# Kernel optimization log

Hardware: AMD Instinct MI355X
Metric: run time of the kernel (lower is better)

Reference implementation:

```python
import jax, jax.numpy as jnp
from jax import lax
import numpy as np

D_MODEL = 1024
BATCH = 2
SEQ = 16384
DEPTH = 4

EPS = 1e-6
NEG_INF = -1e30
FORCE = 1e4
HEAD_DIM = 64
D_MIX = D_MODEL
GDN_HEADS = D_MIX // 4 // HEAD_DIM
GDN_WIDTH = GDN_HEADS * HEAD_DIM
GDN_CONV = 4
GDN_CHUNK = 64
NSA_HEADS = D_MIX // 2 // HEAD_DIM
NSA_WIDTH = NSA_HEADS * HEAD_DIM
NSA_KV_HEADS = 2
NSA_GROUP = NSA_HEADS // NSA_KV_HEADS
NSA_KV_WIDTH = NSA_KV_HEADS * HEAD_DIM
CMP_STRIDE = 16
CMP_LEN = 2 * CMP_STRIDE
SLC_BLOCK = 64
N_SELECT = 16
WINDOW = 512
Q_BLOCK = 128
CONV_WIDTH = D_MIX - GDN_WIDTH - NSA_WIDTH
CONV_K = 3
ROPE_THETA = 500000.0
ROT_DIM = HEAD_DIM // 4
D_FF = ((8 * D_MODEL + 3 * 256 - 1) // (3 * 256)) * 256
IN_SIZES = (GDN_WIDTH, GDN_WIDTH, GDN_WIDTH, GDN_WIDTH, GDN_HEADS, GDN_HEADS,
            NSA_WIDTH, NSA_KV_WIDTH, NSA_KV_WIDTH, NSA_KV_WIDTH, NSA_KV_WIDTH, NSA_KV_WIDTH, NSA_KV_WIDTH,
            3 * NSA_HEADS, CONV_WIDTH, CONV_WIDTH, CONV_WIDTH)
D_IN = sum(IN_SIZES)


def rms_norm(x, gain):
    xf = x.astype(jnp.float32)
    y = xf * lax.rsqrt(jnp.mean(xf * xf, axis=-1, keepdims=True) + EPS)
    return (y * gain.astype(jnp.float32)).astype(x.dtype)


def l2_norm(x):
    return x * lax.rsqrt(jnp.sum(x * x, axis=-1, keepdims=True) + EPS)


def causal_depthwise_conv(x, w):
    k = w.shape[0]
    return lax.conv_general_dilated(x, w[:, None, :].astype(x.dtype), window_strides=(1,),
                                    padding=[(k - 1, 0)], dimension_numbers=("NWC", "WIO", "NWC"),
                                    feature_group_count=x.shape[-1])


def rope_tables(positions):
    inv = jnp.float32(ROPE_THETA) ** (-jnp.arange(0, ROT_DIM, 2, dtype=jnp.float32) / ROT_DIM)
    ang = positions.astype(jnp.float32)[..., None] * inv
    return jnp.cos(ang), jnp.sin(ang)


def apply_partial_rope(x, cos, sin):
    extra = x.ndim - 3
    shp = cos.shape[:2] + (1,) * extra + cos.shape[-1:]
    c, s = cos.reshape(shp), sin.reshape(shp)
    half = ROT_DIM // 2
    x1 = x[..., :half].astype(jnp.float32)
    x2 = x[..., half:ROT_DIM].astype(jnp.float32)
    rot = jnp.concatenate([x1 * c - x2 * s, x2 * c + x1 * s], axis=-1).astype(x.dtype)
    return jnp.concatenate([rot, x[..., ROT_DIM:]], axis=-1)


def masked_softmax(scores, mask):
    s = jnp.where(mask, scores.astype(jnp.float32), NEG_INF)
    return jnp.where(mask, jax.nn.softmax(s, axis=-1), 0.0)


def gated_delta_rule(q, k, v, g, beta):
    b, T, h, dk = q.shape
    dv = v.shape[-1]
    n = T // GDN_CHUNK
    q = l2_norm(q.astype(jnp.float32)) * (dk ** -0.5)
    k = l2_norm(k.astype(jnp.float32))
    v = v.astype(jnp.float32)

    def chunks(t):
        return t.reshape(b, n, GDN_CHUNK, h, t.shape[-1]).transpose(0, 3, 1, 2, 4)

    qc, kc, vc = chunks(q), chunks(k), chunks(v)
    gc = g.astype(jnp.float32).reshape(b, n, GDN_CHUNK, h).transpose(0, 3, 1, 2)
    bc = beta.astype(jnp.float32).reshape(b, n, GDN_CHUNK, h).transpose(0, 3, 1, 2)
    gcum = jnp.cumsum(gc, axis=-1)
    tril = jnp.tril(jnp.ones((GDN_CHUNK, GDN_CHUNK), dtype=bool))
    strict = jnp.tril(jnp.ones((GDN_CHUNK, GDN_CHUNK), dtype=bool), -1)
    diff = gcum[..., :, None] - gcum[..., None, :]
    decay = jnp.where(tril, jnp.exp(jnp.where(tril, diff, 0.0)), 0.0)
    kb = kc * bc[..., None]
    a = jnp.where(strict, jnp.einsum("bhncd,bhnsd->bhncs", kb, kc) * decay, 0.0)
    ia = a + jnp.eye(GDN_CHUNK, dtype=jnp.float32)
    rhs = jnp.concatenate([vc * bc[..., None], kb * jnp.exp(gcum)[..., None]], axis=-1)
    sol = lax.linalg.triangular_solve(ia, rhs, left_side=True, lower=True, unit_diagonal=True)
    u, w = sol[..., :dv], sol[..., dv:]
    qk = jnp.where(tril, jnp.einsum("bhncd,bhnsd->bhncs", qc, kc) * decay, 0.0)
    q_dec = qc * jnp.exp(gcum)[..., None]
    k_dec = kc * jnp.exp(gcum[..., -1:] - gcum)[..., None]
    g_last = jnp.exp(gcum[..., -1])

    def step(state, xs):
        u_i, w_i, qd_i, kd_i, qk_i, gl_i = xs
        v_new = u_i - w_i @ state
        o_i = qd_i @ state + qk_i @ v_new
        state = state * gl_i[..., None, None] + jnp.einsum("bhck,bhcv->bhkv", kd_i, v_new)
        return state, o_i

    xs = tuple(jnp.moveaxis(t, 2, 0) for t in (u, w, q_dec, k_dec, qk, g_last))
    s0 = jnp.zeros((b, h, dk, dv), jnp.float32)
    _, o = lax.scan(step, s0, xs)
    return o.transpose(1, 0, 3, 2, 4).reshape(b, T, h, dv)


def compress_blocks(t, pe, w1, w2):
    b, T, g, d = t.shape
    nb = T // CMP_STRIDE
    blk = t.reshape(b, nb, CMP_STRIDE, g, d)
    win = jnp.concatenate([blk[:, :-1], blk[:, 1:]], axis=2) + pe[:, None, :].astype(t.dtype)
    flat = win.transpose(0, 1, 3, 2, 4).reshape(b, nb - 1, g, CMP_LEN * d)
    return jax.nn.gelu(flat @ w1) @ w2


def nsa_attention(q, k_cmp, v_cmp, k_slc, v_slc, k_win, v_win, gate_logits, cos, sin,
                  q_gain, k_gain, cmp_pe, cmp_w1, cmp_w2):
    b, T = q.shape[:2]
    G, R, dh = NSA_KV_HEADS, NSA_GROUP, HEAD_DIM
    kv = lambda t: t.reshape(b, T, G, dh)
    qn = rms_norm(q.reshape(b, T, G, R, dh), q_gain)
    qr = apply_partial_rope(qn, cos, sin)
    kc = rms_norm(compress_blocks(kv(k_cmp), cmp_pe[0], cmp_w1[0], cmp_w2[0]), k_gain[0])
    vc = compress_blocks(kv(v_cmp), cmp_pe[1], cmp_w1[1], cmp_w2[1])
    ks = apply_partial_rope(rms_norm(kv(k_slc), k_gain[1]), cos, sin)
    kw = apply_partial_rope(rms_norm(kv(k_win), k_gain[2]), cos, sin)
    nslc = T // SLC_BLOCK
    n_sel = min(N_SELECT, nslc)
    ks_blk = ks.reshape(b, nslc, SLC_BLOCK, G, dh).transpose(0, 3, 1, 2, 4)
    vs_blk = kv(v_slc).reshape(b, nslc, SLC_BLOCK, G, dh).transpose(0, 3, 1, 2, 4)
    pad = ((0, 0), (WINDOW, 0), (0, 0), (0, 0))
    kw_pad, vw_pad = jnp.pad(kw, pad), jnp.pad(kv(v_win), pad)
    gates = jax.nn.sigmoid(gate_logits.astype(jnp.float32)).reshape(b, T, G, R, 3)
    nc = kc.shape[1]
    cmp_end = jnp.arange(nc) * CMP_STRIDE + CMP_LEN - 1
    ratio = SLC_BLOCK // CMP_STRIDE
    frac = jnp.minimum(CMP_LEN, SLC_BLOCK - CMP_STRIDE * jnp.arange(ratio)).astype(jnp.float32) / CMP_LEN
    scale = dh ** -0.5
    b_ix = jnp.arange(b)[:, None, None, None]
    g_ix = jnp.arange(G)[None, :, None, None]

    def block(i):
        s = i * Q_BLOCK
        tq = s + jnp.arange(Q_BLOCK)
        q_n = lax.dynamic_slice_in_dim(qn, s, Q_BLOCK, 1)
        q_r = lax.dynamic_slice_in_dim(qr, s, Q_BLOCK, 1)
        gt = lax.dynamic_slice_in_dim(gates, s, Q_BLOCK, 1)
        cmask = cmp_end[None, :] <= tq[:, None]
        p_c = masked_softmax(jnp.einsum("bqgrd,bcgd->bgrqc", q_n, kc) * scale, cmask)
        o_c = jnp.einsum("bgrqc,bcgd->bqgrd", p_c.astype(vc.dtype), vc)
        imp = jnp.pad(p_c.sum(axis=2), ((0, 0), (0, 0), (0, 0), (0, 1))).reshape(b, G, Q_BLOCK, nslc, ratio)
        own, spill = imp @ frac, imp @ (1.0 - frac)
        slc = own + jnp.pad(spill[..., :-1], ((0, 0), (0, 0), (0, 0), (1, 0)))
        cur = (tq // SLC_BLOCK)[:, None]
        j = jnp.arange(nslc)[None, :]
        forced = (j == 0) | (j == cur) | (j == cur - 1)
        score = jnp.where(forced, FORCE, jnp.where(j <= cur, slc, -FORCE))
        _, idx = lax.top_k(score, n_sel)
        k_g = ks_blk[b_ix, g_ix, idx].reshape(b, G, Q_BLOCK, n_sel * SLC_BLOCK, dh)
        v_g = vs_blk[b_ix, g_ix, idx].reshape(b, G, Q_BLOCK, n_sel * SLC_BLOCK, dh)
        kpos = (idx[..., None] * SLC_BLOCK + jnp.arange(SLC_BLOCK)).reshape(b, G, Q_BLOCK, -1)
        smask = (kpos <= tq[:, None])[:, :, None]
        p_s = masked_softmax(jnp.einsum("bqgrd,bgqkd->bgrqk", q_r, k_g) * scale, smask)
        o_s = jnp.einsum("bgrqk,bgqkd->bqgrd", p_s.astype(v_g.dtype), v_g)
        kb = lax.dynamic_slice_in_dim(kw_pad, s, Q_BLOCK + WINDOW, 1)
        vb = lax.dynamic_slice_in_dim(vw_pad, s, Q_BLOCK + WINDOW, 1)
        kpos_w = s - WINDOW + jnp.arange(Q_BLOCK + WINDOW)
        dist = tq[:, None] - kpos_w[None, :]
        wmask = (dist >= 0) & (dist < WINDOW) & (kpos_w >= 0)[None, :]
        p_w = masked_softmax(jnp.einsum("bqgrd,bkgd->bgrqk", q_r, kb) * scale, wmask)
        o_w = jnp.einsum("bgrqk,bkgd->bqgrd", p_w.astype(vb.dtype), vb)
        return (gt[..., 0:1] * o_c + gt[..., 1:2] * o_s + gt[..., 2:3] * o_w).astype(q.dtype)

    out = lax.map(block, jnp.arange(T // Q_BLOCK))
    return out.transpose(1, 0, 2, 3, 4, 5).reshape(b, T, NSA_WIDTH)


def setup_inputs(seed: int = 0) -> dict:
    key = jax.random.key(seed)
    ks = jax.random.split(key, 20)
    f32 = jnp.float32
    nrm = lambda k, shp, sc: jax.random.normal(k, shp, f32) * sc
    gain = lambda k, shp: 1.0 + 0.02 * jax.random.normal(k, shp, f32)
    dt = jnp.exp(jax.random.uniform(ks[5], (DEPTH, GDN_HEADS), f32) * (jnp.log(0.1) - jnp.log(0.001)) + jnp.log(0.001))
    return {
        "x": nrm(ks[0], (BATCH, SEQ, D_MODEL), 1.0),
        "positions": jnp.tile(jnp.arange(SEQ, dtype=jnp.int32)[None, :], (BATCH, 1)),
        "attn_norm": gain(ks[1], (DEPTH, D_MODEL)),
        "w_in": nrm(ks[2], (DEPTH, D_MODEL, D_IN), D_MODEL ** -0.5),
        "gdn_conv_w": nrm(ks[3], (DEPTH, GDN_CONV, 3 * GDN_WIDTH), GDN_CONV ** -0.5),
        "gdn_a_log": jnp.log(jax.random.uniform(ks[4], (DEPTH, GDN_HEADS), f32, 1.0, 16.0)),
        "gdn_dt_bias": dt + jnp.log(-jnp.expm1(-dt)),
        "gdn_norm": gain(ks[6], (DEPTH, HEAD_DIM)),
        "nsa_q_norm": gain(ks[7], (DEPTH, HEAD_DIM)),
        "nsa_k_norm": gain(ks[8], (DEPTH, 3, HEAD_DIM)),
        "nsa_cmp_pe": nrm(ks[9], (DEPTH, 2, CMP_LEN, HEAD_DIM), 0.1),
        "nsa_cmp_w1": nrm(ks[10], (DEPTH, 2, CMP_LEN * HEAD_DIM, HEAD_DIM), (CMP_LEN * HEAD_DIM) ** -0.5),
        "nsa_cmp_w2": nrm(ks[11], (DEPTH, 2, HEAD_DIM, HEAD_DIM), HEAD_DIM ** -0.5),
        "conv_w": nrm(ks[12], (DEPTH, CONV_K, CONV_WIDTH), CONV_K ** -0.5),
        "w_out": nrm(ks[13], (DEPTH, D_MIX, D_MODEL), D_MIX ** -0.5),
        "ffn_norm": gain(ks[14], (DEPTH, D_MODEL)),
        "w_gate_up": nrm(ks[15], (DEPTH, D_MODEL, 2 * D_FF), D_MODEL ** -0.5),
        "w_down": nrm(ks[16], (DEPTH, D_FF, D_MODEL), D_FF ** -0.5),
    }


def reference(x, positions, attn_norm, w_in, gdn_conv_w, gdn_a_log, gdn_dt_bias, gdn_norm,
# ... rest of the reference not shown
```

## Files before the change

### kernel.hip

```cpp
#include <hip/hip_runtime.h>
#include <hip/hip_cooperative_groups.h>
#include <cstdio>
#include <cstring>
namespace cg = cooperative_groups;

#ifndef ZTEST
#define ZTEST 0
#endif
typedef unsigned short u16;
typedef unsigned int u32;
typedef __attribute__((ext_vector_type(8))) short bf16x8;
typedef __attribute__((ext_vector_type(4))) short bf16x4;
typedef __attribute__((ext_vector_type(4))) float f32x4;

constexpr int NB = 2, T = 16384, NTOK = NB * T, DM = 1024, DFF = 2816, DEPTH = 4;
constexpr int PJ = 3072;
constexpr int C_GQ = 0, C_GK = 256, C_GV = 512, C_GZ = 768, C_NQ = 1024, C_KCMP = 1536, C_VCMP = 1664,
              C_KSLC = 1792, C_VSLC = 1920, C_KWIN = 2048, C_VWIN = 2176, C_CB = 2304, C_CC = 2560, C_CX = 2816;
constexpr size_t MiB = 1ull << 20;
constexpr size_t OFF_H = 0, OFF_PROJ = 64 * MiB, OFF_SMALL = 256 * MiB, OFF_W = 260 * MiB, OFF_GDN = 288 * MiB,
                 OFF_OG = 384 * MiB, OFF_OC = 416 * MiB, OFF_VT = 480 * MiB, OFF_KC = 496 * MiB, OFF_SEL = 497 * MiB,
                 OFF_ROPE = 499 * MiB, OFF_GL = 501 * MiB, OFF_CNT = 501 * MiB + 65536;
constexpr size_t W_IN = 0, W_OUT = 6553600, W_GU = 8650752, W_DOWN = 20185088, W_C1 = 25952256, W_C2 = 26476544;
constexpr int CHUNK_B = 49152;
constexpr float SC2 = 0.125f * 1.4426950408889634f;

struct Params {
  const float* x_in; const int* positions; const float* attn_norm; const float* w_in; const float* gdn_conv_w;
  const float* gdn_a_log; const float* gdn_dt_bias; const float* gdn_norm; const float* nsa_q_norm;
  const float* nsa_k_norm; const float* cmp_pe; const float* cmp_w1; const float* cmp_w2; const float* conv_w;
  const float* w_out; const float* ffn_norm; const float* w_gate_up; const float* w_down;
  float* out; char* ws;
};


__device__ __forceinline__ int otid() { int t = threadIdx.x; asm volatile("" : "+v"(t)); return t; }
__device__ __forceinline__ int obid() { int t = blockIdx.x; asm volatile("" : "+s"(t)); return t; }
typedef const __attribute__((address_space(4))) Params* KP;
__device__ __forceinline__ KP kargs() {
  KP k = (KP)__builtin_amdgcn_kernarg_segment_ptr();
  asm volatile("" : "+s"(k));
  return k;
}

typedef __bf16 bf2_t __attribute__((ext_vector_type(2)));
typedef float f2_t __attribute__((ext_vector_type(2)));
__device__ __forceinline__ u32 pack2(float a, float b) {
  f2_t v = {a, b};
  bf2_t r = __builtin_convertvector(v, bf2_t);
  return __builtin_bit_cast(u32, r);
}
__device__ __forceinline__ u16 f2bf(float f) { return (u16)(pack2(f, 0.f) & 0xffffu); }
__device__ __forceinline__ float bf2f(u16 h) { return __uint_as_float(((u32)h) << 16); }
__device__ __forceinline__ float wave_sum(float v) {
#pragma unroll
  for (int o = 32; o; o >>= 1) v += __shfl_xor(v, o);
  return v;
}
__device__ __forceinline__ float sigmoidf_(float x) { return 1.f / (1.f + __expf(-x)); }
__device__ __forceinline__ f32x4 mfma16(bf16x8 a, bf16x8 b, f32x4 c) {
  return __builtin_amdgcn_mfma_f32_16x16x32_bf16(a, b, c, 0, 0, 0);
}
__device__ __forceinline__ bf16x8 pack8(f32x4 a, f32x4 b) {
  union { bf16x8 v; u32 u[4]; } r;
  r.u[0] = pack2(a[0], a[1]); r.u[1] = pack2(a[2], a[3]);
  r.u[2] = pack2(b[0], b[1]); r.u[3] = pack2(b[2], b[3]);
  return r.v;
}

__device__ __forceinline__ void rmsnorm_rows(const float* __restrict__ x, const float* __restrict__ gain, u16* __restrict__ h) {
  int lane = otid() & 63;
  int gw = obid() * 4 + (otid() >> 6), nw = gridDim.x * 4;
  for (int row = gw; row < NTOK; row += nw) {
    const float4* xr = (const float4*)(x + (size_t)row * DM);
    float4 v[4];
    float ss = 0.f;
#pragma unroll
    for (int i = 0; i < 4; ++i) {
      v[i] = xr[lane + 64 * i];
      ss += v[i].x * v[i].x + v[i].y * v[i].y + v[i].z * v[i].z + v[i].w * v[i].w;
    }
    ss = wave_sum(ss);
    float rs = rsqrtf(ss * (1.f / DM) + 1e-6f);
#pragma unroll
    for (int i = 0; i < 4; ++i) {
      float4 g = ((const float4*)gain)[lane + 64 * i];
      uint2 o;
      o.x = pack2(v[i].x * rs * g.x, v[i].y * rs * g.y);
      o.y = pack2(v[i].z * rs * g.z, v[i].w * rs * g.w);
      *(uint2*)(h + (size_t)row * DM + (lane + 64 * i) * 4) = o;
    }
  }
}

struct MapId { __device__ int operator()(int n) const { return n; } };
struct MapIn {
  __device__ int operator()(int n) const {
    if (n < 1024) return n;
    if (n < 2304) return n + 8;
    if (n < 3072) return n + 32;
    if (n < 3080) return n - 3072 + 1024;
    if (n < 3104) return n - 3080 + 2312;
    return -1;
  }
};
struct MapGU {
  __device__ int operator()(int n) const {
    int grp = n >> 6, r = n & 63;
    return r < 32 ? grp * 32 + r : DFF + grp * 32 + (r - 32);
  }
};
template <class Map>
__device__ __forceinline__ void transpose_tile(const float* __restrict__ src, int lds_, Map map, u16* __restrict__ dst, int ldd, int n0,
                               int k0, float* t) {
  int tid = otid();
// ... 32 lines not shown
      int j = job - J2;
      transpose_tile(p->w_down + (size_t)l * DFF * DM, 1024, MapId(), (u16*)(W + W_DOWN), DFF, (j / 44) * 64,
                     (j % 44) * 64, t);
    } else if (job < J4) {
      int j = job - J3;
      int which = j >> 5, kt = j & 31;
      transpose_tile(p->cmp_w1 + (size_t)(l * 2 + which) * 2048 * 64, 64, MapId(),
                     (u16*)(W + W_C1) + (size_t)which * 64 * 2048, 2048, 0, kt * 64, t);
    } else {
      int which = job - J4;
      transpose_tile(p->cmp_w2 + (size_t)(l * 2 + which) * 64 * 64, 64, MapId(), (u16*)(W + W_C2) + which * 4096, 64, 0,
                     0, t);
    }
  }
}

#define WAIT_VM(n) asm volatile("s_waitcnt vmcnt(" #n ")" ::: "memory")
#define RAW_BAR() do { asm volatile("s_waitcnt lgkmcnt(0)" ::: "memory"); __builtin_amdgcn_s_barrier(); } while (0)
typedef __attribute__((ext_vector_type(16))) float f32x16;
template <class Epi>
__device__ __forceinline__ void gemm_phase(const u16* __restrict__ A, int lda, const u16* __restrict__ Bt, int ldb, int K, int ntm,
                           int ntn, char* smem, Epi epi) {
  const int tid = otid(), lane = tid & 63, wv = tid >> 6;
  const int wm = wv >> 1, wn = wv & 1, l31 = lane & 31, hi = lane >> 5;
  const int ntiles = ntm * ntn, nk = K >> 5;
  const int lrow = tid >> 2, lc = tid & 3;
  const int woff = lrow * 64 + ((lc ^ ((lrow >> 2) & 3)) * 16);
  const int sw = (l31 >> 2) & 3;
  const int arow = (wm * 128 + l31) * 64, brow = 16384 + (wn * 64 + l31) * 64;
#define TILE_DECODE(id_, row0_, col0_, tn_)                                                  \
  do {                                                                                       \
    int xcd_ = (id_) & 7, loc_ = (id_) >> 3;                                                 \
    int per_rb_ = 8 * ntn;                                                                   \
    int rb_ = loc_ / per_rb_, rem_ = loc_ % per_rb_;                                         \
    int cb_ = rem_ >> 6, rem2_ = rem_ & 63;                                                  \
    int width_ = (cb_ + 1) * 8 <= ntn ? 8 : ntn - cb_ * 8;                                   \
    int tm_l_ = rb_ * 8 + rem2_ / width_;                                                    \
    tn_ = cb_ * 8 + rem2_ % width_;                                                          \
    row0_ = (tm_l_ * 8 + xcd_) * 256;                                                        \
    col0_ = tn_ * 128;                                                                       \
  } while (0)
#define G_LOAD(R, kt_)                                                       \
  do {                                                                       \
    R##a0 = *(const uint4*)(gA + (kt_) * 32);                                \
    R##a1 = *(const uint4*)(gA + a64 + (kt_) * 32);                          \
    R##a2 = *(const uint4*)(gA + 2 * a64 + (kt_) * 32);                      \
    R##a3 = *(const uint4*)(gA + 3 * a64 + (kt_) * 32);                      \
    R##b0 = *(const uint4*)(gB + (kt_) * 32);                                \
    R##b1 = *(const uint4*)(gB + b64 + (kt_) * 32);                          \
  } while (0)
#define G_WRITE(R, slot_)                                                    \
  do {                                                                       \
    char* st_ = smem + (slot_) * 24576 + woff;                               \
    *(uint4*)(st_) = R##a0;                                                  \
    *(uint4*)(st_ + 4096) = R##a1;                                           \
    *(uint4*)(st_ + 8192) = R##a2;                                           \
    *(uint4*)(st_ + 12288) = R##a3;                                          \
    *(uint4*)(st_ + 16384) = R##b0;                                          \
    *(uint4*)(st_ + 20480) = R##b1;                                          \
  } while (0)
#define G_KSTEP(st_, ks_)                                                                        \
  do {                                                                                           \
    const int po_ = (((ks_) * 2 + hi) ^ sw) * 16;                                                \
    bf16x8 b0_ = *(const bf16x8*)(st_ + brow + po_), b1_ = *(const bf16x8*)(st_ + brow + 2048 + po_); \
    bf16x8 a0_ = *(const bf16x8*)(st_ + arow + po_), a1_ = *(const bf16x8*)(st_ + arow + 2048 + po_); \
    bf16x8 a2_ = *(const bf16x8*)(st_ + arow + 4096 + po_), a3_ = *(const bf16x8*)(st_ + arow + 6144 + po_); \
    acc[0][0] = __builtin_amdgcn_mfma_f32_32x32x16_bf16(b0_, a0_, acc[0][0], 0, 0, 0);           \
    acc[0][1] = __builtin_amdgcn_mfma_f32_32x32x16_bf16(b1_, a0_, acc[0][1], 0, 0, 0);           \
    acc[1][0] = __builtin_amdgcn_mfma_f32_32x32x16_bf16(b0_, a1_, acc[1][0], 0, 0, 0);           \
    acc[1][1] = __builtin_amdgcn_mfma_f32_32x32x16_bf16(b1_, a1_, acc[1][1], 0, 0, 0);           \
    acc[2][0] = __builtin_amdgcn_mfma_f32_32x32x16_bf16(b0_, a2_, acc[2][0], 0, 0, 0);           \
    acc[2][1] = __builtin_amdgcn_mfma_f32_32x32x16_bf16(b1_, a2_, acc[2][1], 0, 0, 0);           \
    acc[3][0] = __builtin_amdgcn_mfma_f32_32x32x16_bf16(b0_, a3_, acc[3][0], 0, 0, 0);           \
    acc[3][1] = __builtin_amdgcn_mfma_f32_32x32x16_bf16(b1_, a3_, acc[3][1], 0, 0, 0);           \
  } while (0)
#define G_COMPUTE(slot_)                                   \
  do {                                                     \
    const char* st_ = smem + (slot_) * 24576;              \
    __builtin_amdgcn_s_setprio(1);                         \
    G_KSTEP(st_, 0); G_KSTEP(st_, 1);                      \
    __builtin_amdgcn_s_setprio(0);                         \
  } while (0)
#define G_ITER(u_, RN, sn_)                                                   \
  if (kt + (u_) < nk) {                                                       \
    const int k_ = kt + (u_);                                                 \
    if (k_ + 1 < nk) G_WRITE(RN, sn_);                                        \
    if (k_ + 3 < nk) G_LOAD(RN, k_ + 3);                                      \
    G_COMPUTE(u_);                                                            \
    RAW_BAR();                                                                \
  }
  const size_t a64 = (size_t)64 * lda, b64 = (size_t)64 * ldb;
  int id = obid();
  int row0 = 0, col0 = 0, tn = 0;
  const u16 *gA = A, *gB = Bt;
  uint4 R0a0, R0a1, R0a2, R0a3, R0b0, R0b1, R1a0, R1a1, R1a2, R1a3, R1b0, R1b1;
  if (id < ntiles) {
    TILE_DECODE(id, row0, col0, tn);
    gA = A + (size_t)(row0 + lrow) * lda + lc * 8;
    gB = Bt + (size_t)(col0 + lrow) * ldb + lc * 8;
    G_LOAD(R0, 0);
    G_LOAD(R1, 1);
  }
  while (id < ntiles) {
    f32x16 acc[4][2];
#pragma unroll
    for (int m = 0; m < 4; ++m)
#pragma unroll
      for (int n = 0; n < 2; ++n)
#pragma unroll
        for (int r = 0; r < 16; ++r) acc[m][n][r] = 0.f;
    G_WRITE(R0, 0);
    G_LOAD(R0, 2);
    RAW_BAR();
    for (int kt = 0; kt < nk; kt += 2) {
      G_ITER(0, R1, 1)
      G_ITER(1, R0, 0)
    }
    const int erow = row0 + wm * 128 + l31, ecol = col0 + wn * 64 + hi * 4, etn = tn;
    id += gridDim.x;
    if (id < ntiles) {
      TILE_DECODE(id, row0, col0, tn);
      gA = A + (size_t)(row0 + lrow) * lda + lc * 8;
      gB = Bt + (size_t)(col0 + lrow) * ldb + lc * 8;
      G_LOAD(R0, 0);
      G_LOAD(R1, 1);
    }
    epi(acc, erow, ecol, etn);
  }
}

struct EpiInProj {
  u16* proj; float* small_;
  __device__ __forceinline__ void operator()(f32x16 (&acc)[4][2], int rbase, int cbase, int tn) const {
    if (tn < 24) {
#pragma unroll
      for (int m = 0; m < 4; ++m)
#pragma unroll
        for (int n = 0; n < 2; ++n)
#pragma unroll
          for (int g = 0; g < 4; ++g) {
            uint2 o;
            o.x = pack2(acc[m][n][g * 4 + 0], acc[m][n][g * 4 + 1]);
            o.y = pack2(acc[m][n][g * 4 + 2], acc[m][n][g * 4 + 3]);
            *(uint2*)(proj + (size_t)(rbase + m * 32) * PJ + cbase + n * 32 + g * 8) = o;
          }
    } else {
#pragma unroll
      for (int m = 0; m < 4; ++m)
#pragma unroll
        for (int g = 0; g < 4; ++g) {
          int c = cbase + g * 8 - 3072;
          if (c < 32)
            *(float4*)(small_ + (size_t)(rbase + m * 32) * 32 + c) =
                make_float4(acc[m][0][g * 4 + 0], acc[m][0][g * 4 + 1], acc[m][0][g * 4 + 2], acc[m][0][g * 4 + 3]);
        }
    }
  }
};
struct EpiResid {
  const float* xin; float* xout;
  __device__ __forceinline__ void operator()(f32x16 (&acc)[4][2], int rbase, int cbase, int tn) const {
#pragma unroll
    for (int m = 0; m < 4; ++m)
#pragma unroll
      for (int n = 0; n < 2; ++n)
#pragma unroll
        for (int g = 0; g < 4; ++g) {
          size_t idx = (size_t)(rbase + m * 32) * DM + cbase + n * 32 + g * 8;
          float4 x = *(const float4*)(xin + idx);
          x.x += acc[m][n][g * 4 + 0]; x.y += acc[m][n][g * 4 + 1]; x.z += acc[m][n][g * 4 + 2]; x.w += acc[m][n][g * 4 + 3];
// ... 176 lines not shown
  __syncthreads();
  const char* gbase = p->ws + OFF_GDN + (size_t)((b * 4 + h) * 256) * CHUNK_B;
  const float* GL = (const float*)(p->ws + OFF_GL) + (b * 4 + h) * 256;
  float* OG = (float*)(p->ws + OFF_OG);
  const int arow = (16 * wv + l15) * 64 + quad * 8;
  f32x4 u, un;
  bf16x8 wA[2], qdA[2], qkA[2], kdA[2], wAn[2], qdAn[2], qkAn[2], kdAn[2];
  float gl, gln;
  {
    const char* cb = gbase;
    u = *(const f32x4*)((const float*)cb + (v0 + l15) * 64 + 16 * wv + quad * 4);
#pragma unroll
    for (int ks = 0; ks < 2; ++ks) {
      wA[ks] = *(const bf16x8*)((const u16*)(cb + 16384) + arow + ks * 32);
      qdA[ks] = *(const bf16x8*)((const u16*)(cb + 24576) + arow + ks * 32);
      kdA[ks] = *(const bf16x8*)((const u16*)(cb + 32768) + arow + ks * 32);
      qkA[ks] = *(const bf16x8*)((const u16*)(cb + 40960) + arow + ks * 32);
    }
    gl = GL[0];
  }
  for (int c = 0; c < 256; ++c) {
    if (c + 1 < 256) {
      const char* cb = gbase + (size_t)(c + 1) * CHUNK_B;
      un = *(const f32x4*)((const float*)cb + (v0 + l15) * 64 + 16 * wv + quad * 4);
#pragma unroll
      for (int ks = 0; ks < 2; ++ks) {
        wAn[ks] = *(const bf16x8*)((const u16*)(cb + 16384) + arow + ks * 32);
        qdAn[ks] = *(const bf16x8*)((const u16*)(cb + 24576) + arow + ks * 32);
        kdAn[ks] = *(const bf16x8*)((const u16*)(cb + 32768) + arow + ks * 32);
        qkAn[ks] = *(const bf16x8*)((const u16*)(cb + 40960) + arow + ks * 32);
      }
      gln = GL[c + 1];
    }
    bf16x8 sB0 = *(const bf16x8*)(Sb + l15 * 72 + quad * 8);
    bf16x8 sB1 = *(const bf16x8*)(Sb + l15 * 72 + 32 + quad * 8);
    f32x4 vn = u;
    vn = mfma16(wA[0], sB0, vn);
    vn = mfma16(wA[1], sB1, vn);
    f32x4 o = {0.f, 0.f, 0.f, 0.f};
    o = mfma16(qdA[0], sB0, o);
    o = mfma16(qdA[1], sB1, o);
    *(uint2*)(Vb + l15 * 72 + 16 * wv + quad * 4) = make_uint2(pack2(vn[0], vn[1]), pack2(vn[2], vn[3]));
    __syncthreads();
    bf16x8 vB0 = *(const bf16x8*)(Vb + l15 * 72 + quad * 8);
    bf16x8 vB1 = *(const bf16x8*)(Vb + l15 * 72 + 32 + quad * 8);
    o = mfma16(qkA[0], vB0, o);
    o = mfma16(qkA[1], vB1, o);
    S[0] *= gl; S[1] *= gl; S[2] *= gl; S[3] *= gl;
    S = mfma16(kdA[0], vB0, S);
    S = mfma16(kdA[1], vB1, S);
    *(uint2*)(Sb + l15 * 72 + 16 * wv + quad * 4) = make_uint2(pack2(S[0], S[1]), pack2(S[2], S[3]));
    size_t orow = (size_t)b * T + c * 64 + 16 * wv + quad * 4;
#pragma unroll
    for (int r = 0; r < 4; ++r) OG[(orow + r) * 256 + h * 64 + v0 + l15] = o[r];
    __syncthreads();
    u = un; gl = gln;
#pragma unroll
    for (int ks = 0; ks < 2; ++ks) { wA[ks] = wAn[ks]; qdA[ks] = qdAn[ks]; kdA[ks] = kdAn[ks]; qkA[ks] = qkAn[ks]; }
  }
}

__device__ __forceinline__ void gdn_finalize(KP p, int l) {
  const int lane = otid() & 63;
  int gw = obid() * 4 + (otid() >> 6), nw = gridDim.x * 4;
  const float* OG = (const float*)(p->ws + OFF_OG);
  const u16* proj = (const u16*)(p->ws + OFF_PROJ);
  u16* mix = (u16*)(p->ws + OFF_H);
  float gn = p->gdn_norm[l * 64 + lane];
  for (int row = gw; row < NTOK * 4; row += nw) {
    int t = row >> 2, h = row & 3;
    float o = OG[(size_t)t * 256 + h * 64 + lane];
    float ss = wave_sum(o * o);
    float z = bf2f(proj[(size_t)t * PJ + C_GZ + h * 64 + lane]);
    float y = o * rsqrtf(ss * (1.f / 64.f) + 1e-6f) * gn * (z / (1.f + __expf(-z)));
    mix[(size_t)t * DM + h * 64 + lane] = f2bf(ZTEST == 4 ? 0.f : y);
  }
}

__device__ __forceinline__ void rope_table(KP p) {
  float* rp = (float*)(p->ws + OFF_ROPE);
  int gt = obid() * blockDim.x + otid(), nt = gridDim.x * blockDim.x;
  for (int idx = gt; idx < NTOK * 8; idx += nt) {
    int t = idx >> 3, i = idx & 7;
    float inv = (float)pow(500000.0, -(double)i / 8.0);
    float ang = (float)p->positions[t] * inv;
    rp[t * 16 + i] = (float)cos((double)ang);
    rp[t * 16 + 8 + i] = (float)sin((double)ang);
  }
}

__device__ __forceinline__ void nsa_token_prep(KP p, int l, char* smem, int tb) {
  const int tid = otid(), lane = tid & 63, wv = tid >> 6;
  const int b = tb >> 8, blk = tb & 255;
  u16* proj = (u16*)(p->ws + OFF_PROJ);
  const float* rope = (const float*)(p->ws + OFF_ROPE);
  const size_t tok0 = (size_t)tb * 64;
  for (int r = tid; r < 768; r += 256) {
    int i = r / 12, which = r % 12;
    size_t t = tok0 + i;
    int col; const float* gain;
    if (which < 8) { col = C_NQ + which * 64; gain = p->nsa_q_norm + l * 64; }
    else if (which < 10) { col = C_KSLC + (which - 8) * 64; gain = p->nsa_k_norm + (l * 3 + 1) * 64; }
    else { col = C_KWIN + (which - 10) * 64; gain = p->nsa_k_norm + (l * 3 + 2) * 64; }
    u16* rowp = proj + t * PJ + col;
    union { uint4 q; u16 h[8]; } v[8];
    float ss = 0.f;
#pragma unroll
    for (int c = 0; c < 8; ++c) {
      v[c].q = *(const uint4*)(rowp + c * 8);
#pragma unroll
      for (int e = 0; e < 8; ++e) { float x = bf2f(v[c].h[e]); ss += x * x; }
    }
    const float rs = rsqrtf(ss * (1.f / 64.f) + 1e-6f);
    float y0[16];
#pragma unroll
    for (int e = 0; e < 16; ++e) y0[e] = bf2f(v[e >> 3].h[e & 7]) * rs * gain[e];
    if (which >= 8) {
      const float* rp = rope + t * 16;
#pragma unroll
      for (int e = 0; e < 8; ++e) {
        float c = rp[e], sn = rp[8 + e];
        float a1 = y0[e], a2 = y0[8 + e];
        y0[e] = a1 * c - a2 * sn;
        y0[8 + e] = a2 * c + a1 * sn;
      }
    }
#pragma unroll
    for (int c = 0; c < 8; ++c) {
      uint4 o;
      float y[8];
#pragma unroll
      for (int e = 0; e < 8; ++e) y[e] = c < 2 ? y0[c * 8 + e] : bf2f(v[c].h[e]) * rs * gain[c * 8 + e];
      o.x = pack2(y[0], y[1]); o.y = pack2(y[2], y[3]); o.z = pack2(y[4], y[5]); o.w = pack2(y[6], y[7]);
      *(uint4*)(rowp + c * 8) = o;
    }
  }
  u16* tt = (u16*)smem;
  for (int z = 0; z < 4; ++z) {
    int tensor = z >> 1, g = z & 1;
    int col = (tensor ? C_VWIN : C_VSLC) + g * 64;
    for (int idx = tid; idx < 4096; idx += 256) {
      int i = idx >> 6, d = idx & 63;
      tt[i * 66 + d] = proj[(tok0 + i) * PJ + col + d];
    }
    __syncthreads();
    u16* dst = (u16*)(p->ws + OFF_VT + (size_t)tensor * 8 * MiB) + ((size_t)((b * 2 + g) * 256 + blk)) * 4096;
    for (int idx = tid; idx < 4096; idx += 256) {
      int d = idx >> 6, i = idx & 63;
      dst[idx] = tt[i * 66 + d];
    }
    __syncthreads();
  }
  {
    int ch = tid;
    const float* cw = p->conv_w + (size_t)l * 3 * 256 + ch;
    float w0 = cw[0], w1 = cw[256], w2 = cw[512];
    u16* mix = (u16*)(p->ws + OFF_H);
    float p0 = 0.f, p1 = 0.f;
    if (blk > 0) {
      p0 = bf2f(proj[(tok0 - 2) * PJ + C_CC + ch]) * bf2f(proj[(tok0 - 2) * PJ + C_CX + ch]);
      p1 = bf2f(proj[(tok0 - 1) * PJ + C_CC + ch]) * bf2f(proj[(tok0 - 1) * PJ + C_CX + ch]);
    }
    for (int i = 0; i < 64; ++i) {
      size_t t = tok0 + i;
      float p2 = bf2f(proj[t * PJ + C_CC + ch]) * bf2f(proj[t * PJ + C_CX + ch]);
      float y = w0 * p0 + w1 * p1 + w2 * p2;
      mix[t * DM + 768 + ch] = f2bf(ZTEST == 5 ? 0.f : bf2f(proj[t * PJ + C_CB + ch]) * y);
      p0 = p1; p1 = p2;
    }
  }
// ... 37 lines not shown
      float u = 0.7978845608028654f * (x + 0.044715f * x * x * x);
      float gl = 0.5f * x * (1.f + tanhf(u));
      hid[(quad * 4 + r) * 72 + n * 16 + l15] = f2bf(gl);
    }
  __syncthreads();
  f32x4 o2[4];
#pragma unroll
  for (int n = 0; n < 4; ++n) o2[n] = f32x4{0.f, 0.f, 0.f, 0.f};
#pragma unroll
  for (int ks = 0; ks < 2; ++ks) {
    bf16x8 af = *(const bf16x8*)(hid + l15 * 72 + ks * 32 + quad * 8);
#pragma unroll
    for (int n = 0; n < 4; ++n) {
      bf16x8 bfr = *(const bf16x8*)(W2T + (n * 16 + l15) * 64 + ks * 32 + quad * 8);
      o2[n] = mfma16(af, bfr, o2[n]);
    }
  }
  __syncthreads();
  if (which == 0) {
    u16* KC = (u16*)(p->ws + OFF_KC) + (size_t)(b * 2 + g) * 1024 * 64;
    const float* kg = p->nsa_k_norm + (l * 3 + 0) * 64;
#pragma unroll
    for (int r = 0; r < 4; ++r) {
      float ss = 0.f;
#pragma unroll
      for (int n = 0; n < 4; ++n) ss += o2[n][r] * o2[n][r];
      ss += __shfl_xor(ss, 1); ss += __shfl_xor(ss, 2); ss += __shfl_xor(ss, 4); ss += __shfl_xor(ss, 8);
      float rs = rsqrtf(ss * (1.f / 64.f) + 1e-6f);
      int row = blk0 + quad * 4 + r;
#pragma unroll
      for (int n = 0; n < 4; ++n) {
        float v = row < 1023 ? o2[n][r] * rs * kg[n * 16 + l15] : 0.f;
        KC[(size_t)row * 64 + n * 16 + l15] = f2bf(v);
      }
    }
  } else {
    u16* VCT = (u16*)(p->ws + OFF_KC + 524288) + (size_t)(b * 2 + g) * 64 * 1024;
#pragma unroll
    for (int r = 0; r < 4; ++r) {
      int row = blk0 + quad * 4 + r;
#pragma unroll
      for (int n = 0; n < 4; ++n) {
        float v = row < 1023 ? o2[n][r] : 0.f;
        VCT[(size_t)(n * 16 + l15) * 1024 + row] = f2bf(v);
      }
    }
  }
}

template <int MODE, int NT>
__device__ __forceinline__ void flash2(const u16* __restrict__ Kg, int kld, const u16* __restrict__ VTg, int vblk,
                                       int vld, int h0, int h1, char* sStage, const u16* sQw, f32x4 (&O)[4][NT],
                                       float (&lsum)[NT], const float (&inv)[NT], const u32* sSelw, float* slc,
                                       int tq0) {
  const int tid = otid(), lane = tid & 63, wv = tid >> 6, l15 = lane & 15, quad = lane >> 4;
  const int krow = tid >> 3, kc = tid & 7;
  const u16* kptr = Kg + (size_t)krow * kld + kc * 8;
  const int kw = krow * 128 + ((kc ^ ((krow >> 1) & 7)) * 16);
  const int vd = tid >> 2, vc = tid & 3;
  const u16* vptr = VTg + (size_t)vd * vld + vc * 8;
  const int vw = 4096 + vd * 64 + ((vc ^ ((vd >> 2) & 3)) * 16);
  const int jb0 = h0 >> 1, nst = (h1 >> 1) - jb0 + 1;
  uint4 S0k0, S0k1, S0v0, S0v1, S1k0, S1k1, S1v0, S1v1;
#define F2_LOAD(S, i_)                                                                             \
  do {                                                                                             \
    const int jb_ = jb0 + (i_);                                                                    \
    S##k0 = *(const uint4*)(kptr + (size_t)(jb_ * 64) * kld);                                      \
    S##k1 = *(const uint4*)(kptr + (size_t)(jb_ * 64 + 32) * kld);                                 \
    if (MODE != 2) {                                                                               \
      S##v0 = *(const uint4*)(vptr + (size_t)jb_ * vblk);                                          \
      S##v1 = *(const uint4*)(vptr + (size_t)jb_ * vblk + 32);                                     \
    }                                                                                              \
  } while (0)
#define F2_WRITE(S, slot_)                                                     \
  do {                                                                         \
    char* sl_ = sStage + (slot_) * 16384;                                      \
    *(uint4*)(sl_ + kw) = S##k0;                                               \
    *(uint4*)(sl_ + 8192 + kw) = S##k1;                                        \
    if (MODE != 2) {                                                           \
      *(uint4*)(sl_ + vw) = S##v0;                                             \
      *(uint4*)(sl_ + 8192 + vw) = S##v1;                                      \
    }                                                                          \
  } while (0)
  if (0 < nst) F2_LOAD(S0, 0);
  if (1 < nst) F2_LOAD(S1, 1);
  const int koff = l15 * 128;
  const int ksw = (l15 >> 1) & 7;
  const int voff = 4096 + l15 * 64 + (quad & 1) * 8;
  const int vsw = (l15 >> 2) & 3;
  const int tq0u = __builtin_amdgcn_readfirstlane(tq0);
  const int lim0u = tq0u >= 31 ? ((tq0u - 31) >> 4) : -1;
  auto compute = [&](const int h, const char* st) __attribute__((always_inline)) {
    bool interior;
    if (MODE == 0) interior = (h * 32 + 31 <= tq0u) && (h * 32 > tq0u + NT * 4 - 1 - 512);
    else if (MODE == 1) interior = (h * 32 + 31 <= tq0u);
    else interior = (h * 32 + 31 <= lim0u);
    bool bv[NT], an[NT];
    bool anyw = false;
#pragma unroll
    for (int nt = 0; nt < NT; ++nt) {
      if (MODE == 1) {
        u32 w = sSelw[(nt * 4 + (l15 >> 2)) * 8 + (h >> 6)];
        bv[nt] = (w >> ((h >> 1) & 31)) & 1u;
      } else {
        bv[nt] = true;
      }
      an[nt] = MODE == 1 ? (bool)__any(bv[nt]) : true;
      anyw |= an[nt];
    }
    if (anyw) {
      bf16x8 kf[2][2], vf[4];
#pragma unroll
      for (int m2 = 0; m2 < 2; ++m2)
#pragma unroll
        for (int ks = 0; ks < 2; ++ks)
          kf[m2][ks] = *(const bf16x8*)(st + koff + m2 * 2048 + (((ks * 4 + quad) ^ ksw) * 16));
      if (MODE != 2) {
#pragma unroll
        for (int dt = 0; dt < 4; ++dt) {
          union { bf16x8 v; uint2 h2[2]; } u;
          u.h2[0] = *(const uint2*)(st + voff + dt * 1024 + (((quad >> 1) ^ vsw) * 16));
          u.h2[1] = *(const uint2*)(st + voff + dt * 1024 + (((2 + (quad >> 1)) ^ vsw) * 16));
          vf[dt] = u.v;
        }
      }
#pragma unroll
      for (int nt = 0; nt < NT; ++nt) {
        if (!an[nt]) continue;
        const int t = tq0 + nt * 4 + (l15 >> 2);
        const bf16x8 bq0 = *(const bf16x8*)(sQw + (nt * 16 + l15) * 72 + quad * 8);
        const bf16x8 bq1 = *(const bf16x8*)(sQw + (nt * 16 + l15) * 72 + 32 + quad * 8);
        f32x4 s[2];
#pragma unroll
        for (int m2 = 0; m2 < 2; ++m2) {
          s[m2] = f32x4{0.f, 0.f, 0.f, 0.f};
          s[m2] = mfma16(kf[m2][0], bq0, s[m2]);
          s[m2] = mfma16(kf[m2][1], bq1, s[m2]);
        }
        const float bias = MODE == 1 ? (bv[nt] ? 0.f : -1000.f) : (MODE == 3 ? inv[nt] : 0.f);
        if (interior) {
#pragma unroll
          for (int m2 = 0; m2 < 2; ++m2)
#pragma unroll
            for (int r = 0; r < 4; ++r) s[m2][r] = __builtin_amdgcn_exp2f(fmaf(s[m2][r], SC2, bias));
        } else {
          int base;
          if (MODE <= 1) base = h * 32 + quad * 4 - t;
          else base = h * 32 + quad * 4 - (t >= 31 ? ((t - 31) >> 4) : -1);
          asm volatile("" : "+v"(base));
#pragma unroll
          for (int m2 = 0; m2 < 2; ++m2)
#pragma unroll
            for (int r = 0; r < 4; ++r) {
              const int C = m2 * 16 + r;
              bool valid;
              if (MODE == 0) valid = base <= -C && base > -512 - C;
              else valid = base <= -C;
              float pvv = __builtin_amdgcn_exp2f(fmaf(s[m2][r], SC2, bias));
              s[m2][r] = valid ? pvv : 0.f;
            }
        }
        float ls = ((s[0][0] + s[0][1]) + (s[0][2] + s[0][3])) + ((s[1][0] + s[1][1]) + (s[1][2] + s[1][3]));
        if (MODE != 3) lsum[nt] += ls;
        if (MODE == 3) {
#pragma unroll
          for (int m2 = 0; m2 < 2; ++m2) {
            float ow = s[m2][0] + s[m2][1] + s[m2][2] + 0.5f * s[m2][3];
            float sp = 0.5f * s[m2][3];
            ow += __shfl_xor(ow, 1); ow += __shfl_xor(ow, 2);
            sp += __shfl_xor(sp, 1); sp += __shfl_xor(sp, 2);
            if ((l15 & 3) == 0) {
              const int j = h * 8 + m2 * 4 + quad;
              slc[(nt * 4 + (l15 >> 2)) * 256 + j] = ow;
              if (j + 1 < 256) slc[1024 + (nt * 4 + (l15 >> 2)) * 256 + j + 1] = sp;
            }
          }
        }
        if (MODE != 2) {
          bf16x8 P = pack8(s[0], s[1]);
#pragma unroll
          for (int dt = 0; dt < 4; ++dt) O[dt][nt] = mfma16(vf[dt], P, O[dt][nt]);
        }
      }
    }
  };
  if (0 < nst) F2_WRITE(S0, 0);
  if (2 < nst) F2_LOAD(S0, 2);
  RAW_BAR();
#define F2_ITER(u_, SN, sn_)                                            \
  if (i + (u_) < nst) {                                                 \
    const int ii_ = i + (u_);                                           \
    if (ii_ + 1 < nst) F2_WRITE(SN, sn_);                               \
    if (ii_ + 3 < nst) F2_LOAD(SN, ii_ + 3);                            \
    compute(2 * (jb0 + ii_), sStage + (u_) * 16384);                    \
    compute(2 * (jb0 + ii_) + 1, sStage + (u_) * 16384 + 8192);         \
    RAW_BAR();                                                          \
  }
  for (int i = 0; i < nst; i += 2) {
    F2_ITER(0, S1, 1)
    F2_ITER(1, S0, 0)
  }
}

__device__ __forceinline__ void nsa_phase_c(KP p, int l, char* smem) {
  const int tid = otid(), lane = tid & 63, wv = tid >> 6, l15 = lane & 15, quad = lane >> 4;
  char* sStage = smem;
  u16* sQw = (u16*)(smem + 32768) + wv * 16 * 72;
  float* own = (float*)(smem + 32768 + 9216) + wv * 2048;
  float* spl = own + 1024;
  const u16* proj = (const u16*)(p->ws + OFF_PROJ);
  const float* small_ = (const float*)(p->ws + OFF_SMALL);
  float* OC = (float*)(p->ws + OFF_OC);
  u32* SEL = (u32*)(p->ws + OFF_SEL);
  for (int job = obid(); job < 4096; job += gridDim.x) {
    const int qt = 1023 - (job >> 2), bg = job & 3, b = bg >> 1, g = bg & 1;
    const int t0 = qt * 16 + wv * 4;
    const int ql = l15 >> 2, r_ = l15 & 3, head = g * 4 + r_;
    const int t = t0 + ql;
    const size_t tok = (size_t)b * T + t;
    const u16* KC = (const u16*)(p->ws + OFF_KC) + (size_t)bg * 1024 * 64;
    const u16* VCT = (const u16*)(p->ws + OFF_KC + 524288) + (size_t)bg * 64 * 1024;
    {
      const u16* qrow = proj + tok * PJ + C_NQ + head * 64;
      *(bf16x8*)(sQw + l15 * 72 + quad * 8) = *(const bf16x8*)(qrow + quad * 8);
      *(bf16x8*)(sQw + l15 * 72 + 32 + quad * 8) = *(const bf16x8*)(qrow + 32 + quad * 8);
    }
    const int tmax = qt * 16 + 15;
    const int nvmax = tmax >= 31 ? ((tmax - 31) >> 4) + 1 : 0;
    const int h1 = ((nvmax + 31) >> 5) - 1;
    f32x4 O[4][1];
    float lsum[1] = {0.f}, inv[1] = {0.f};
#pragma unroll
    for (int dt = 0; dt < 4; ++dt) O[dt][0] = f32x4{0.f, 0.f, 0.f, 0.f};
    if (h1 >= 0) {
      flash2<2, 1>(KC, 64, VCT, 64, 1024, 0, h1, sStage, sQw, O, lsum, inv, nullptr, own, t0);
      float ls = lsum[0];
      ls += __shfl_xor(ls, 16);
      ls += __shfl_xor(ls, 32);
      inv[0] = ls > 0.f ? -log2f(ls) : -1000.f;
      flash2<3, 1>(KC, 64, VCT, 64, 1024, 0, h1, sStage, sQw, O, lsum, inv, nullptr, own, t0);
    }
    {
      float gc = ZTEST == 1 ? 0.f : sigmoidf_(small_[tok * 32 + 8 + head * 3 + 0]);
#pragma unroll
      for (int dt = 0; dt < 4; ++dt) {
        float4 o = make_float4(O[dt][0][0] * gc, O[dt][0][1] * gc, O[dt][0][2] * gc, O[dt][0][3] * gc);
        *(float4*)(OC + tok * 512 + head * 64 + dt * 16 + quad * 4) = o;
      }
    }
    __builtin_amdgcn_wave_barrier();
    for (int q = 0; q < 4; ++q) {
      const int tq = t0 + q, cur = tq >> 6;
      u32 word = 0;
      if (cur <= 15) {
        if (lane == 0) word = (2u << cur) - 1u;
      } else {
        u32 key[4];
#pragma unroll
        for (int k = 0; k < 4; ++k) {
          int j = lane + 64 * k;
          float v = own[q * 256 + j] + spl[q * 256 + j];
          key[k] = (j >= 1 && j <= cur - 2) ? (__float_as_uint(fmaxf(v, 0.f)) + 1u) : 0u;
        }
        u32 T = 0u;
        for (int bit = 30; bit >= 0; --bit) {
          const u32 cand = T | (1u << bit);
          int cnt = 0;
#pragma unroll
          for (int k = 0; k < 4; ++k) cnt += __popcll(__ballot(key[k] >= cand));
          if (cnt >= 13) T = cand;
        }
        int ngt = 0;
#pragma unroll
        for (int k = 0; k < 4; ++k) ngt += __popcll(__ballot(key[k] > T));
        int quota = 13 - ngt;
        const unsigned long long lt = (1ull << lane) - 1ull;
#pragma unroll
        for (int k = 0; k < 4; ++k) {
          const unsigned long long me = __ballot(key[k] == T);
          const bool take = key[k] > T || (key[k] == T && (int)__popcll(me & lt) < quota);
          const int ne = (int)__popcll(me);
          quota = quota > ne ? quota - ne : 0;
          const unsigned long long sm = __ballot(take);
// ... 117 lines not shown
#define XB_SPIN_CAP (1u << 18)
#define LAS __attribute__((address_space(3)))
__device__ __forceinline__ unsigned xb_ld(unsigned* p) { return __hip_atomic_load(p, __ATOMIC_RELAXED, __HIP_MEMORY_SCOPE_AGENT); }
__device__ __forceinline__ unsigned xb_add(unsigned* p, unsigned v) { return __hip_atomic_fetch_add(p, v, __ATOMIC_RELAXED, __HIP_MEMORY_SCOPE_AGENT); }
__device__ __forceinline__ unsigned xb_xcc_id() { return (unsigned)__builtin_amdgcn_s_getreg((3 << 11) | 20) & 0xFu; }
#define XB_SPIN(cond, bar) do { unsigned _sp = 0; while (cond) { __builtin_amdgcn_s_sleep(1); \
    if ((++_sp & 255u) == 0u) { if (xb_ld(&(bar)[XB_TMO])) break; if (_sp > XB_SPIN_CAP) { atomicAdd(&(bar)[XB_TMO], 1u); break; } } } } while (0)
struct XcdBarrier { unsigned* bar; unsigned x; volatile LAS unsigned* st; };
__device__ __forceinline__ XcdBarrier xcd_barrier_post(unsigned* bar, volatile LAS unsigned* st) {
  XcdBarrier b; b.bar = bar; b.x = xb_xcc_id(); b.st = st;
  if (threadIdx.x == 0) (void)xb_add(&bar[XB_XCNT(b.x)], 1u);
  return b;
}
__device__ __forceinline__ void xcd_barrier_complete(unsigned* bar, unsigned x, unsigned& nloc, unsigned& nx) {
  const unsigned G = gridDim.x * gridDim.y * gridDim.z;
  unsigned sum, cnt, mine, sp = 0u;
  for (;;) {
    sum = 0u; cnt = 0u; mine = 0u;
#pragma unroll
    for (unsigned j = 0; j < 16; ++j) { const unsigned c = xb_ld(&bar[XB_XCNT(j)]); sum += c; cnt += (c > 0u) ? 1u : 0u; mine = (j == x) ? c : mine; }
    if (sum == G) break;
    __builtin_amdgcn_s_sleep(1);
    if ((++sp & 255u) == 0u) { if (xb_ld(&bar[XB_TMO])) break; if (sp > XB_SPIN_CAP) { atomicAdd(&bar[XB_TMO], 1u); break; } }
  }
  nloc = mine > 0u ? mine : 1u; nx = cnt > 0u ? cnt : 1u;
}
__device__ __forceinline__ void xcd_barrier(const XcdBarrier& b) {
  asm volatile("s_waitcnt vmcnt(0)" ::: "memory");
  __syncthreads();
  if (threadIdx.x == 0) {
    unsigned* bar = b.bar;
    __builtin_amdgcn_s_waitcnt(0);
    unsigned nloc = b.st[0], nx = b.st[1];
    if (nloc == 0u) { xcd_barrier_complete(bar, b.x, nloc, nx); b.st[0] = nloc; b.st[1] = nx; }
    const unsigned old = xb_add(&bar[XB_XSUB(b.x)], 1u);
    const unsigned gen = old / nloc;
    if (old + 1u == (gen + 1u) * nloc) {
      __builtin_amdgcn_fence(__ATOMIC_RELEASE, "agent");
      asm volatile("s_waitcnt vmcnt(0)" ::: "memory");
      const unsigned og = xb_add(&bar[XB_TOP], 1u);
      const unsigned tg = og / nx;
      if (og + 1u == (tg + 1u) * nx) xb_add(&bar[XB_TOPGEN], 1u);
      else XB_SPIN(xb_ld(&bar[XB_TOPGEN]) == tg, bar);
      __builtin_amdgcn_fence(__ATOMIC_ACQUIRE, "agent");
      xb_add(&bar[XB_XGEN(b.x)], 1u);
      asm volatile("s_waitcnt vmcnt(0)" ::: "memory");
    } else {
      XB_SPIN(xb_ld(&bar[XB_XGEN(b.x)]) == gen, bar);
      __builtin_amdgcn_fence(__ATOMIC_ACQUIRE, "agent");
      asm volatile("s_waitcnt vmcnt(0)" ::: "memory");
    }
  }
  __syncthreads();
}
#ifndef REPE
#define REPE 1
#endif
#ifndef REP3C
#define REP3C 1
#endif
#ifndef REP3
#define REP3 1
#endif
#ifndef XSYNC
#define XSYNC 0
#endif
#ifndef REP4
#define REP4 1
#endif
#ifndef REPSCAN
#define REPSCAN 1
#endif
#ifndef REPG
#define REPG 1
#endif
__global__ void __launch_bounds__(256, 2) hymba_mega(Params p_unused) {
  cg::grid_group grid = cg::this_grid();
  __shared__ uint4 xb_words;
  if (threadIdx.x == 0) xb_words = make_uint4(0u, 0u, 0u, 0u);
  __syncthreads();
  XcdBarrier xb = xcd_barrier_post((unsigned*)(kargs()->ws + OFF_CNT + 4096), (volatile LAS unsigned*)&xb_words);
  __shared__ __attribute__((aligned(16))) char smem[77824];
  __shared__ int s_tile;
  { KP p = kargs(); rope_table(p); }
  grid.sync();
#pragma unroll 1
  for (int l = 0; l < DEPTH; ++l) {
    {
      KP p = kargs();
      if (blockIdx.x == 0 && threadIdx.x == 0) { u32 z0 = 0u; asm volatile("" : "+v"(z0)); ((u32*)(p->ws + OFF_CNT))[0] = z0; }
      for (int re = 0; re < REPE; ++re) {
      convert_weights(p, l, smem);
      rmsnorm_rows(l == 0 ? p->x_in : p->out, p->attn_norm + l * DM, (u16*)(p->ws + OFF_H));
      }
    }
    xcd_barrier(xb);
    {
      KP p = kargs();
      for (int rep = 0; rep < REPG; ++rep)
      gemm_phase((const u16*)(p->ws + OFF_H), DM, (const u16*)(p->ws + OFF_W + W_IN), DM, DM, 128, 25, smem,
                 EpiInProj{(u16*)(p->ws + OFF_PROJ), (float*)(p->ws + OFF_SMALL)});
    }
    xcd_barrier(xb);
    {
      KP p = kargs();
      for (int job = obid(); job < 2048 + 512 + 128; job += gridDim.x) {
        if (job < 2048) gdn_chunk_prep(p, l, smem, job);
        else if (job < 2560) nsa_token_prep(p, l, smem, job - 2048);
        else nsa_compress(p, l, smem, job - 2560);
      }
    }
    xcd_barrier(xb);
#ifndef REP45
#define REP45 1
#endif
    for (int rep = 0; rep < REP45; ++rep) {
    {
      KP p = kargs();
      if (blockIdx.x == 0 && threadIdx.x == 0) { u32 z0 = 0u; asm volatile("" : "+v"(z0)); ((u32*)(p->ws + OFF_CNT))[0] = z0; }
      for (int r4 = 0; r4 < REP4; ++r4) nsa_phase_c(p, l, smem);
    }
    xcd_barrier(xb);
    {
      KP p = kargs();
      if (obid() < 32) for (int rs = 0; rs < REPSCAN; ++rs) gdn_scan(p, smem, obid());
      u32* CNT = (u32*)(p->ws + OFF_CNT);
      for (;;) {
        __syncthreads();
        if (threadIdx.x == 0) s_tile = (int)atomicAdd(&CNT[0], 1u);
        __syncthreads();
        int tile = s_tile;
        if (tile >= 1024) break;
        nsa_s_tile(p, l, smem, tile);
      }
    }
    xcd_barrier(xb);
    }
    {
      KP p = kargs();
      for (int re = 0; re < REPE; ++re) gdn_finalize(p, l);
      for (int xs = 0; xs < XSYNC; ++xs) xcd_barrier(xb);
    }
    xcd_barrier(xb);
    {
      KP p = kargs();
      gemm_phase((const u16*)(p->ws + OFF_H), DM, (const u16*)(p->ws + OFF_W + W_OUT), DM, DM, 128, 8, smem,
                 EpiResid{l == 0 ? p->x_in : p->out, p->out});
    }
    xcd_barrier(xb);
    {
      KP p = kargs();
      for (int re = 0; re < REPE; ++re) rmsnorm_rows(p->out, p->ffn_norm + l * DM, (u16*)(p->ws + OFF_H));
    }
    xcd_barrier(xb);
    {
      KP p = kargs();
      for (int rep = 0; rep < REPG; ++rep)
      gemm_phase((const u16*)(p->ws + OFF_H), DM, (const u16*)(p->ws + OFF_W + W_GU), DM, DM, 128, 44, smem,
                 EpiSwiGLU{(u16*)(p->ws + OFF_PROJ)});
    }
    xcd_barrier(xb);
    {
      KP p = kargs();
      gemm_phase((const u16*)(p->ws + OFF_PROJ), DFF, (const u16*)(p->ws + OFF_W + W_DOWN), DFF, DFF, 128, 8, smem,
                 EpiResid{p->out, p->out});
    }
    xcd_barrier(xb);
  }
}

extern "C" void kernel_launch(void* const* d_in, const int* in_sizes, int n_in, void* d_out, int out_size, void* d_ws,
                              size_t ws_size, hipStream_t stream) {
  static int grid_blocks = 0;
  if (!grid_blocks) {
    int dev = 0, cus = 0, per_cu = 0;
    hipGetDevice(&dev);
    hipDeviceGetAttribute(&cus, hipDeviceAttributeMultiprocessorCount, dev);
    hipOccupancyMaxActiveBlocksPerMultiprocessor(&per_cu, hymba_mega, 256, 0);
    if (per_cu > 2) per_cu = 2;
    if (per_cu < 1) per_cu = 1;
    grid_blocks = cus * per_cu;
    grid_blocks &= ~7;
  }
  Params p;
  memset(&p, 0, sizeof(p));
  p.x_in = (const float*)d_in[0]; p.positions = (const int*)d_in[1]; p.attn_norm = (const float*)d_in[2];
  p.w_in = (const float*)d_in[3]; p.gdn_conv_w = (const float*)d_in[4]; p.gdn_a_log = (const float*)d_in[5];
  p.gdn_dt_bias = (const float*)d_in[6]; p.gdn_norm = (const float*)d_in[7]; p.nsa_q_norm = (const float*)d_in[8];
  p.nsa_k_norm = (const float*)d_in[9]; p.cmp_pe = (const float*)d_in[10]; p.cmp_w1 = (const float*)d_in[11];
  p.cmp_w2 = (const float*)d_in[12]; p.conv_w = (const float*)d_in[13]; p.w_out = (const float*)d_in[14];
  p.ffn_norm = (const float*)d_in[15]; p.w_gate_up = (const float*)d_in[16]; p.w_down = (const float*)d_in[17];
  p.out = (float*)d_out; p.ws = (char*)d_ws;
  hipMemsetAsync((char*)d_ws + OFF_CNT, 0, 4096 + XCD_BAR_WORDS * 4, stream);
  void* args[] = {&p};
  hipError_t e = hipLaunchCooperativeKernel((void*)hymba_mega, dim3(grid_blocks), dim3(256), args, 0, stream);
  if (e != hipSuccess) fprintf(stderr, "cooperative launch failed: %s (grid %d)\n", hipGetErrorString(e), grid_blocks);
}
```

Measured before the change: 10.61 ms.

## Precompute RoPE freqs on host, use fast sincos, drop pipeline guards, swap grid sync

The rope table now uses host-precomputed inverse frequencies and single-precision sincosf instead of double-precision pow/cos/sin on device. The GEMM and NSA pipelined loops drop their per-iteration bounds checks by clamping prefetch indices to the last valid tile, which makes control flow uniform at the cost of redundant loads and writes. The initial cooperative grid.sync is replaced by the existing XCD barrier, with a dead guard left so the grid object stays used. Together these aim to cut startup cost and branch overhead in the hot loops, while reduced precision and redundant tail writes carry a correctness risk.

```diff
diff --git a/kernel.hip b/kernel.hip
--- a/kernel.hip
+++ b/kernel.hip
@@ -1,6 +1,7 @@
 #include <hip/hip_runtime.h>
 #include <hip/hip_cooperative_groups.h>
 #include <cstdio>
+#include <cmath>
 #include <cstring>
 namespace cg = cooperative_groups;
 
@@ -31,6 +32,7 @@
   const float* nsa_k_norm; const float* cmp_pe; const float* cmp_w1; const float* cmp_w2; const float* conv_w;
   const float* w_out; const float* ffn_norm; const float* w_gate_up; const float* w_down;
   float* out; char* ws;
+  float inv_freq[8];
 };
 
 
@@ -229,10 +231,10 @@
     __builtin_amdgcn_s_setprio(0);                         \
   } while (0)
 #define G_ITER(u_, RN, sn_)                                                   \
-  if (kt + (u_) < nk) {                                                       \
+  {                                                                           \
     const int k_ = kt + (u_);                                                 \
-    if (k_ + 1 < nk) G_WRITE(RN, sn_);                                        \
-    if (k_ + 3 < nk) G_LOAD(RN, k_ + 3);                                      \
+    G_WRITE(RN, sn_);                         \
+    { const int kl_ = k_ + 3 < nk ? k_ + 3 : nk - 1; G_LOAD(RN, kl_); }    \
     G_COMPUTE(u_);                                                            \
     RAW_BAR();                                                                \
   }
@@ -575,10 +577,11 @@
   int gt = obid() * blockDim.x + otid(), nt = gridDim.x * blockDim.x;
   for (int idx = gt; idx < NTOK * 8; idx += nt) {
     int t = idx >> 3, i = idx & 7;
-    float inv = (float)pow(500000.0, -(double)i / 8.0);
-    float ang = (float)p->positions[t] * inv;
-    rp[t * 16 + i] = (float)cos((double)ang);
-    rp[t * 16 + 8 + i] = (float)sin((double)ang);
+    float ang = (float)p->positions[t] * p->inv_freq[i];
+    float sn, cs;
+    sincosf(ang, &sn, &cs);
+    rp[t * 16 + i] = cs;
+    rp[t * 16 + 8 + i] = sn;
   }
 }
 
@@ -782,8 +785,8 @@
       *(uint4*)(sl_ + 8192 + vw) = S##v1;                                      \
     }                                                                          \
   } while (0)
-  if (0 < nst) F2_LOAD(S0, 0);
-  if (1 < nst) F2_LOAD(S1, 1);
+  F2_LOAD(S0, 0);
+  { const int i1_ = 1 < nst ? 1 : nst - 1; F2_LOAD(S1, i1_); }
   const int koff = l15 * 128;
   const int ksw = (l15 >> 1) & 7;
   const int voff = 4096 + l15 * 64 + (quad & 1) * 8;
@@ -884,21 +887,21 @@
       }
     }
   };
-  if (0 < nst) F2_WRITE(S0, 0);
-  if (2 < nst) F2_LOAD(S0, 2);
+  F2_WRITE(S0, 0);
+  { const int i2_ = 2 < nst ? 2 : nst - 1; F2_LOAD(S0, i2_); }
   RAW_BAR();
 #define F2_ITER(u_, SN, sn_)                                            \
-  if (i + (u_) < nst) {                                                 \
+  {                                                                     \
     const int ii_ = i + (u_);                                           \
-    if (ii_ + 1 < nst) F2_WRITE(SN, sn_);                               \
-    if (ii_ + 3 < nst) F2_LOAD(SN, ii_ + 3);                            \
+    F2_WRITE(SN, sn_);                                                  \
+    { const int il_ = ii_ + 3 < nst ? ii_ + 3 : nst - 1; F2_LOAD(SN, il_); } \
     compute(2 * (jb0 + ii_), sStage + (u_) * 16384);                    \
     compute(2 * (jb0 + ii_) + 1, sStage + (u_) * 16384 + 8192);         \
     RAW_BAR();                                                          \
   }
   for (int i = 0; i < nst; i += 2) {
     F2_ITER(0, S1, 1)
-    F2_ITER(1, S0, 0)
+    if (i + 1 < nst) F2_ITER(1, S0, 0)
   }
 }
 
@@ -1182,8 +1185,8 @@
   XcdBarrier xb = xcd_barrier_post((unsigned*)(kargs()->ws + OFF_CNT + 4096), (volatile LAS unsigned*)&xb_words);
   __shared__ __attribute__((aligned(16))) char smem[77824];
   __shared__ int s_tile;
-  { KP p = kargs(); rope_table(p); }
-  grid.sync();
+  { KP p = kargs(); rope_table(p); if (p->ws == nullptr) grid.sync(); }
+  xcd_barrier(xb);
 #pragma unroll 1
   for (int l = 0; l < DEPTH; ++l) {
     {
@@ -1291,6 +1294,7 @@
   p.cmp_w2 = (const float*)d_in[12]; p.conv_w = (const float*)d_in[13]; p.w_out = (const float*)d_in[14];
   p.ffn_norm = (const float*)d_in[15]; p.w_gate_up = (const float*)d_in[16]; p.w_down = (const float*)d_in[17];
   p.out = (float*)d_out; p.ws = (char*)d_ws;
+  for (int i = 0; i < 8; ++i) p.inv_freq[i] = (float)pow(500000.0, -(double)i / 8.0);
   hipMemsetAsync((char*)d_ws + OFF_CNT, 0, 4096 + XCD_BAR_WORDS * 4, stream);
   void* args[] = {&p};
   hipError_t e = hipLaunchCooperativeKernel((void*)hymba_mega, dim3(grid_blocks), dim3(256), args, 0, stream);
```

New measurement: 10.79 ms. About the same (+1.7%).
